# Kernel tuning notes

Measured on AMD Instinct MI355X. Metric: run time of the kernel, lower is better.

## Reference

```python
import numpy as np
import jax, jax.numpy as jnp
from jax import lax

D_MODEL = 2048
BATCH = 4
SEQ = 2048
DEPTH = 1

MEM_LEN = 256
NSA_HEADS = 16
NSA_GROUPS = 4
NSA_REP = NSA_HEADS // NSA_GROUPS
NSA_DK = 128
NSA_DV = 128
CMP_LEN = 32
CMP_STRIDE = 16
CMP_HIDDEN = 1024
SEL_LEN = 64
SEL_TOPK = 16
WIN = 512
WIN_QB = 128
SEL_QB = 32
RET_HEADS = 8
RET_DK = 128
RET_DV = 256
RET_CHUNK = 128
ROPE_BASE = 10000.0
X_HEADS = 4
X_DH = 128
D_FF = 4 * D_MODEL
EPS = 1e-6
NEG = -1e30
NSA_Q = NSA_HEADS * NSA_DK
NSA_KW = NSA_GROUPS * NSA_DK
NSA_VW = NSA_GROUPS * NSA_DV
NSA_GATE = NSA_HEADS * 3
RET_QK = RET_HEADS * RET_DK
RET_V = RET_HEADS * RET_DV
IN_SIZES = (NSA_Q, NSA_KW, NSA_VW, NSA_KW, NSA_VW, NSA_KW, NSA_VW, NSA_GATE,
            RET_QK, RET_QK, RET_V, RET_V, D_MODEL, D_MODEL)
IN_WIDTH = sum(IN_SIZES)


def rmsnorm(x, w):
    xf = x.astype(jnp.float32)
    y = xf * lax.rsqrt(jnp.mean(xf * xf, axis=-1, keepdims=True) + EPS)
    return (y * w.astype(jnp.float32)).astype(x.dtype)


def masked_softmax(s, mask):
    p = jax.nn.softmax(jnp.where(mask, s, NEG), axis=-1)
    return p * mask


def split_in(z):
    offs = np.cumsum(np.array(IN_SIZES))[:-1]
    return jnp.split(z, offs, axis=-1)


def nsa_compress(k, pe, w1, w2):
    B, T, G, d = k.shape
    n_cmp = (T - CMP_LEN) // CMP_STRIDE + 1
    idx = np.arange(n_cmp)[:, None] * CMP_STRIDE + np.arange(CMP_LEN)[None, :]
    blk = k[:, idx] + pe[None, None, :, None, :]
    blk = blk.transpose(0, 1, 3, 2, 4).reshape(B, n_cmp, G, CMP_LEN * d)
    return jax.nn.silu(blk @ w1) @ w2


def cmp_attention(q, kc, vc):
    T, n_cmp = q.shape[1], kc.shape[1]
    s = jnp.einsum('btgrd,bcgd->bgrtc', q, kc).astype(jnp.float32) * (NSA_DK ** -0.5)
    t = jnp.arange(T)
    end = jnp.arange(n_cmp) * CMP_STRIDE + CMP_LEN - 1
    mask = end[None, :] <= t[:, None]
    p = masked_softmax(s, mask)
    o = jnp.einsum('bgrtc,bcgd->btgrd', p.astype(vc.dtype), vc)
    return o, p


def select_blocks(p_cmp, T):
    n_cmp = p_cmp.shape[-1]
    n_sel = T // SEL_LEN
    cs = np.arange(n_cmp) * CMP_STRIDE
    js = np.arange(n_sel) * SEL_LEN
    ov = ((cs[:, None] < js[None, :] + SEL_LEN) & (cs[:, None] + CMP_LEN > js[None, :])).astype(np.float32)
    imp = jnp.einsum('bgrtc,cj->bgtj', p_cmp, jnp.asarray(ov))
    t = jnp.arange(T)
    cur = t // SEL_LEN
    j = jnp.arange(n_sel)
    forced = (j[None, :] == 0) | (j[None, :] == cur[:, None]) | (j[None, :] == cur[:, None] - 1)
    future = j[None, :] > cur[:, None]
    imp = jnp.where(forced, jnp.inf, jnp.where(future, -jnp.inf, imp))
    _, idx = lax.top_k(imp, min(SEL_TOPK, n_sel))
    return idx


def sel_attention(q, ks, vs, idx):
    B, T, G, R, d = q.shape
    dv = vs.shape[-1]
    n_sel = T // SEL_LEN
    n = idx.shape[-1]
    kb = ks.reshape(B, n_sel, SEL_LEN, G, d).transpose(0, 3, 1, 2, 4).reshape(B * G, n_sel, SEL_LEN, d)
    vb = vs.reshape(B, n_sel, SEL_LEN, G, dv).transpose(0, 3, 1, 2, 4).reshape(B * G, n_sel, SEL_LEN, dv)
    nq = T // SEL_QB
    qx = q.reshape(B, nq, SEL_QB, G, R, d).transpose(1, 0, 2, 3, 4, 5)
    ix = idx.reshape(B * G, nq, SEL_QB, n).transpose(1, 0, 2, 3)
    gather = jax.vmap(lambda tab, ii: tab[ii])

    def one(args):
        qb, ib, start = args
        kg = gather(kb, ib).reshape(B, G, SEL_QB, n * SEL_LEN, d)
        vg = gather(vb, ib).reshape(B, G, SEL_QB, n * SEL_LEN, dv)
        s = jnp.einsum('bqgrd,bgqkd->bgrqk', qb, kg).astype(jnp.float32) * (NSA_DK ** -0.5)
        tq = start + jnp.arange(SEL_QB)
        tk = (ib.reshape(B, G, SEL_QB, n)[..., None] * SEL_LEN + jnp.arange(SEL_LEN)).reshape(B, G, SEL_QB, n * SEL_LEN)
        mask = (tk <= tq[None, None, :, None])[:, :, None]
        p = masked_softmax(s, mask)
        return jnp.einsum('bgrqk,bgqkd->bqgrd', p.astype(vg.dtype), vg)

    o = lax.map(one, (qx, ix, jnp.arange(nq) * SEL_QB))
    return o.transpose(1, 0, 2, 3, 4, 5).reshape(B, T, G, R, dv)


def win_attention(q, kw, vw):
    B, T, G, R, d = q.shape
    nb = T // WIN_QB
    P = WIN // WIN_QB

    def band(x):
        xp = jnp.pad(x, ((0, 0), (WIN, 0), (0, 0), (0, 0))).reshape(B, nb + P, WIN_QB, G, x.shape[-1])
        return jnp.concatenate([xp[:, j:j + nb] for j in range(P + 1)], axis=2)

    kb, vb = band(kw), band(vw)
    qb = q.reshape(B, nb, WIN_QB, G, R, d)
    s = jnp.einsum('bnqgrd,bnkgd->bgrnqk', qb, kb).astype(jnp.float32) * (NSA_DK ** -0.5)
    blk = jnp.arange(nb)[:, None] * WIN_QB
    tq = blk + jnp.arange(WIN_QB)[None, :]
    tk = blk - WIN + jnp.arange((P + 1) * WIN_QB)[None, :]
    diff = tq[:, :, None] - tk[:, None, :]
    mask = (diff >= 0) & (diff < WIN) & (tk[:, None, :] >= 0)
    p = masked_softmax(s, mask)
    o = jnp.einsum('bgrnqk,bnkgd->bnqgrd', p.astype(vb.dtype), vb)
    return o.reshape(B, T, G, R, vw.shape[-1])


def rotary(x):
    T, d = x.shape[1], x.shape[-1]
    inv = ROPE_BASE ** (-jnp.arange(0, d, 2, dtype=jnp.float32) / d)
    ang = jnp.arange(T, dtype=jnp.float32)[:, None] * inv[None, :]
    cos, sin = jnp.cos(ang)[None, :, None, :], jnp.sin(ang)[None, :, None, :]
    xf = x.astype(jnp.float32)
    x1, x2 = xf[..., 0::2], xf[..., 1::2]
    return jnp.stack([x1 * cos - x2 * sin, x1 * sin + x2 * cos], axis=-1).reshape(xf.shape)


def retention(q, k, v, gn_w):
    B, T, H, dk = q.shape
    dv = v.shape[-1]
    C = RET_CHUNK
    nc = T // C
    qf = rotary(q)
    kf = rotary(k) * (dk ** -0.5)
    log_g = jnp.log1p(-jnp.exp2(-5.0 - jnp.arange(H, dtype=jnp.float32)))
    i = jnp.arange(C, dtype=jnp.float32)
    rel = i[:, None] - i[None, :]
    decay = jnp.where(rel >= 0, jnp.exp(log_g[:, None, None] * jnp.maximum(rel, 0.0)), 0.0)
    qc = qf.reshape(B, nc, C, H, dk)
    kc = kf.reshape(B, nc, C, H, dk)
    vc = v.astype(jnp.float32).reshape(B, nc, C, H, dv)
    s = jnp.einsum('bnchd,bnmhd->bhncm', qc, kc) * decay[:, None]
    o_intra = jnp.einsum('bhncm,bnmhe->bnche', s, vc)
    w_k = jnp.exp(log_g[:, None] * (C - 1 - i)[None, :])
    kv = jnp.einsum('bnmhd,bnmhe,hm->nbhde', kc, vc, w_k)
    g_chunk = jnp.exp(log_g * C)

    def step(state, kv_n):
        return state * g_chunk[None, :, None, None] + kv_n, state

    _, prev = lax.scan(step, jnp.zeros((B, H, dk, dv), jnp.float32), kv)
    w_q = jnp.exp(log_g[:, None] * (i + 1.0)[None, :])
    o_inter = jnp.einsum('bnchd,nbhde->bnche', qc, prev) * w_q.T[None, None, :, :, None]
    o = (o_intra + o_inter).reshape(B, T, H, dv)
    mu = jnp.mean(o, axis=-1, keepdims=True)
    var = jnp.mean(jnp.square(o - mu), axis=-1, keepdims=True)
    o = ((o - mu) * lax.rsqrt(var + EPS)).reshape(B, T, H * dv) * gn_w.astype(jnp.float32)
    return o.astype(v.dtype)


def hybrid_layer(h, mem, attn_norm_w, w_in, cmp_pe_k, cmp_w1_k, cmp_w2_k, cmp_pe_v, cmp_w1_v, cmp_w2_v,
                 w_a, ret_gn_w, w_b, w_out, x_norm_w, mem_norm_w, wq_x, wk_x, wv_x, wo_x,
                 mlp_norm_w, w_up, w_down):
    B, T, _ = h.shape
    G, R = NSA_GROUPS, NSA_REP
    n = rmsnorm(h, attn_norm_w)
    (q_n, k_c, v_c, k_s, v_s, k_w, v_w, g_nsa,
     q_r, k_r, v_r, g_r, gate_a, gate_b) = split_in(n @ w_in)
    q_n = q_n.reshape(B, T, G, R, NSA_DK)
    kv = lambda a, d: a.reshape(B, T, G, d)
    kc = nsa_compress(kv(k_c, NSA_DK), cmp_pe_k, cmp_w1_k, cmp_w2_k)
    vc = nsa_compress(kv(v_c, NSA_DV), cmp_pe_v, cmp_w1_v, cmp_w2_v)
    o_cmp, p_cmp = cmp_attention(q_n, kc, vc)
    idx = select_blocks(p_cmp, T)
    o_sel = sel_attention(q_n, kv(k_s, NSA_DK), kv(v_s, NSA_DV), idx)
    o_win = win_attention(q_n, kv(k_w, NSA_DK), kv(v_w, NSA_DV))
    g3 = jax.nn.sigmoid(g_nsa).reshape(B, T, G, R, 3)
    o_nsa = (g3[..., 0:1] * o_cmp + g3[..., 1:2] * o_sel + g3[..., 2:3] * o_win).reshape(B, T, NSA_HEADS * NSA_DV)
    o_ret = retention(q_r.reshape(B, T, RET_HEADS, RET_DK), k_r.reshape(B, T, RET_HEADS, RET_DK),
                      v_r.reshape(B, T, RET_HEADS, RET_DV), ret_gn_w)
    o_ret = jax.nn.silu(g_r) * o_ret
    merged = jax.nn.sigmoid(gate_a) * (o_nsa @ w_a) + jax.nn.sigmoid(gate_b) * (o_ret @ w_b)
    h = h + merged @ w_out
    nx = rmsnorm(h, x_norm_w)
    m = rmsnorm(mem, mem_norm_w)
    qx = (nx @ wq_x).reshape(B, T, X_HEADS, X_DH)
    kx = (m @ wk_x).reshape(B, m.shape[1], X_HEADS, X_DH)
    vx = (m @ wv_x).reshape(B, m.shape[1], X_HEADS, X_DH)
    sx = jnp.einsum('bthd,bmhd->bhtm', qx, kx).astype(jnp.float32) * (X_DH ** -0.5)
    px = jax.nn.softmax(sx, axis=-1).astype(vx.dtype)
    ox = jnp.einsum('bhtm,bmhd->bthd', px, vx).reshape(B, T, X_HEADS * X_DH)
    h = h + ox @ wo_x
    nm = rmsnorm(h, mlp_norm_w)
    h = h + jnp.square(jax.nn.relu(nm @ w_up)) @ w_down
    return h


def setup_inputs(seed: int = 0) -> dict:
    key = jax.random.key(seed)
    ks = iter(jax.random.split(key, 32))
    L = DEPTH
    f32 = jnp.float32

    def w(shape, fan_in):
        return jax.random.normal(next(ks), shape, f32) * (fan_in ** -0.5)

    def gain(shape):
        return 1.0 + 0.1 * jax.random.normal(next(ks), shape, f32)

    return {
        "x": jax.random.normal(next(ks), (BATCH, SEQ, D_MODEL), f32),
        "mem": jax.random.normal(next(ks), (BATCH, MEM_LEN, D_MODEL), f32),
        "attn_norm_w": gain((L, D_MODEL)),
        "w_in": w((L, D_MODEL, IN_WIDTH), D_MODEL),
        "cmp_pe_k": 0.02 * jax.random.normal(next(ks), (L, CMP_LEN, NSA_DK), f32),
        "cmp_w1_k": w((L, CMP_LEN * NSA_DK, CMP_HIDDEN), CMP_LEN * NSA_DK),
        "cmp_w2_k": w((L, CMP_HIDDEN, NSA_DK), CMP_HIDDEN),
        "cmp_pe_v": 0.02 * jax.random.normal(next(ks), (L, CMP_LEN, NSA_DV), f32),
        "cmp_w1_v": w((L, CMP_LEN * NSA_DV, CMP_HIDDEN), CMP_LEN * NSA_DV),
        "cmp_w2_v": w((L, CMP_HIDDEN, NSA_DV), CMP_HIDDEN),
        "w_a": w((L, NSA_HEADS * NSA_DV, D_MODEL), NSA_HEADS * NSA_DV),
        "ret_gn_w": gain((L, RET_V)),
        "w_b": w((L, RET_V, D_MODEL), RET_V),
        "w_out": w((L, D_MODEL, D_MODEL), D_MODEL),
        "x_norm_w": gain((L, D_MODEL)),
        "mem_norm_w": gain((L, D_MODEL)),
        "wq_x": w((L, D_MODEL, X_HEADS * X_DH), D_MODEL),
        "wk_x": w((L, D_MODEL, X_HEADS * X_DH), D_MODEL),
        "wv_x": w((L, D_MODEL, X_HEADS * X_DH), D_MODEL),
        "wo_x": w((L, X_HEADS * X_DH, D_MODEL), X_HEADS * X_DH),
# ... rest of the reference not shown
```

## Files before the change

kernel.hip:

```cpp
#include <hip/hip_runtime.h>
#include <hip/hip_cooperative_groups.h>
#include <cstdio>
namespace cg = cooperative_groups;

#ifndef ONE_LAUNCH
#define ONE_LAUNCH 1
#endif

#define DI __device__ __forceinline__
typedef unsigned short bfr;
using bf16x8 = __attribute__((ext_vector_type(8))) short;
using s16x4 = __attribute__((ext_vector_type(4))) short;
using f32x16 = __attribute__((ext_vector_type(16))) float;
using u32x4 = __attribute__((ext_vector_type(4))) unsigned;
#define MFMA(a, b, c) __builtin_amdgcn_mfma_f32_32x32x16_bf16((a), (b), (c), 0, 0, 0)

constexpr int DM = 2048, SEQ = 2048, NTOK = 8192;
constexpr int ZS = 15488;
constexpr int ZC_Q = 0, ZC_KC = 2048, ZC_VC = 2560, ZC_KS = 3072, ZC_VS = 3584, ZC_KW = 4096, ZC_VW = 4608,
              ZC_QR = 5120, ZC_KR = 6144, ZC_VR = 7168, ZC_GR = 9216, ZC_GA = 11264, ZC_GB = 13312, ZC_GN = 15360;
constexpr int NPHASE = 16;

constexpr int ZSP = 15616;
constexpr size_t SZ_WINT = (size_t)ZSP * 2048 * 2;
constexpr size_t SZ_ACT = (size_t)NTOK * 2048 * 2;
constexpr size_t OFF_WINT = 0;
constexpr size_t OFF_N = OFF_WINT + SZ_WINT;
constexpr size_t OFF_MERGED = OFF_WINT;
constexpr size_t OFF_ORET = OFF_N;
constexpr size_t OFF_WUPT = 0;
constexpr size_t OFF_WDOWNT = SZ_ACT;
constexpr size_t OFF_Z = OFF_N + SZ_ACT;
constexpr size_t SZ_Z = (size_t)NTOK * ZS * 2;
constexpr size_t OFF_HID = OFF_Z;
constexpr size_t OFF_H = OFF_Z + (size_t)NTOK * 8192 * 2;
constexpr size_t OFF_NX = OFF_H + (size_t)NTOK * 2048 * 4;
constexpr size_t OFF_QX = OFF_NX + SZ_ACT;
constexpr size_t OFF_OX = OFF_QX + (size_t)NTOK * 512 * 2;
static_assert(OFF_OX + (size_t)NTOK * 512 * 2 <= OFF_Z + SZ_Z, "alias overflow");
constexpr size_t OFF_ZC = OFF_Z + SZ_Z;
constexpr size_t OFF_MN = OFF_ZC + (size_t)NTOK * 2048 * 2;
constexpr size_t OFF_W1T = OFF_MN + (size_t)1024 * 2048 * 2;
constexpr size_t OFF_W2T = OFF_W1T + (size_t)2 * 1024 * 4096 * 2;
constexpr size_t OFF_WAT = OFF_W2T + (size_t)2 * 128 * 1024 * 2;
constexpr size_t OFF_WBT = OFF_WAT + (size_t)2048 * 2048 * 2;
constexpr size_t OFF_WOUTT = OFF_WBT + (size_t)2048 * 2048 * 2;
constexpr size_t OFF_WQT = OFF_WOUTT + (size_t)2048 * 2048 * 2;
constexpr size_t OFF_WKT = OFF_WQT + (size_t)512 * 2048 * 2;
constexpr size_t OFF_WVT = OFF_WKT + (size_t)512 * 2048 * 2;
constexpr size_t OFF_WOT = OFF_WVT + (size_t)512 * 2048 * 2;
constexpr size_t OFF_ROPE = OFF_WOT + (size_t)512 * 2048 * 2;
constexpr size_t OFF_HIDC = OFF_ROPE + (size_t)2048 * 64 * 8;
constexpr size_t OFF_KCVC = OFF_HIDC + (size_t)2 * 2048 * 1024 * 2;
constexpr size_t OFF_SELM = OFF_KCVC + (size_t)2 * 2048 * 128 * 2;
constexpr size_t OFF_ONSA = OFF_SELM + (size_t)16 * 2048 * 4;
constexpr size_t OFF_KX = OFF_ONSA + SZ_ACT;
constexpr size_t OFF_VX = OFF_KX + (size_t)1024 * 512 * 2;
constexpr size_t OFF_RSTAT = OFF_VX + (size_t)1024 * 512 * 2;
constexpr size_t OFF_CTR = OFF_RSTAT + (size_t)NTOK * 8 * 2 * 2 * 4;
constexpr size_t OFF_BAR = OFF_CTR + 256;
constexpr size_t BAR_BYTES = 16384;
constexpr size_t OFF_ROWSS = OFF_BAR + BAR_BYTES;
constexpr size_t WS_END = OFF_ROWSS + (size_t)2 * NTOK * 4;

struct Params {
  const float *x, *mem, *attn_norm_w, *w_in, *pe_k, *w1k, *w2k, *pe_v, *w1v, *w2v, *w_a, *gn_w, *w_b, *w_out, *x_norm_w,
      *mem_norm_w, *wq, *wk, *wv, *wo, *mlp_norm_w, *w_up, *w_down, *final_norm_w;
  float* out;
  char* ws;
  int ph_lo, ph_hi;
  int dbg, pad;
};

constexpr int NTHR = 512;
constexpr int SMEM_BYTES = 131072;
__device__ const float ROPE_INV[64] = {1.0f, 0.865964353f, 0.749894261f, 0.649381638f, 0.562341332f, 0.486967534f, 0.421696514f, 0.365174115f, 0.316227764f, 0.273841977f, 0.237137377f, 0.2053525f, 0.177827939f, 0.153992653f, 0.133352131f, 0.115478203f, 0.100000001f, 0.0865964293f, 0.0749894157f, 0.0649381652f, 0.0562341325f, 0.0486967526f, 0.0421696529f, 0.0365174115f, 0.0316227749f, 0.0273841973f, 0.0237137377f, 0.0205352511f, 0.0177827943f, 0.0153992651f, 0.0133352149f, 0.0115478206f, 0.00999999978f, 0.00865964312f, 0.00749894185f, 0.00649381615f, 0.00562341325f, 0.00486967526f, 0.00421696482f, 0.00365174119f, 0.00316227763f, 0.00273841969f, 0.00237137359f, 0.00205352483f, 0.00177827943f, 0.00153992651f, 0.00133352145f, 0.0011547819f, 0.00100000005f, 0.000865964335f, 0.000749894243f, 0.000649381662f, 0.000562341302f, 0.000486967532f, 0.000421696517f, 0.000365174143f, 0.000316227757f, 0.000273841957f, 0.00023713737f, 0.00020535251f, 0.00017782794f, 0.000153992645f, 0.00013335215f, 0.0001154782f};

DI unsigned pack2(float a, float b) {
  typedef float f2 __attribute__((ext_vector_type(2)));
  typedef __bf16 b2 __attribute__((ext_vector_type(2)));
  f2 v = {a, b};
  b2 r = __builtin_convertvector(v, b2);
  return __builtin_bit_cast(unsigned, r);
}
DI float bflo(unsigned u) { return __uint_as_float(u << 16); }
DI float bfhi(unsigned u) { return __uint_as_float(u & 0xffff0000u); }
DI void st_bf4(bfr* p, float a, float b, float c, float d) {
  uint2 v; v.x = pack2(a, b); v.y = pack2(c, d);
  *(uint2*)p = v;
}
DI float wave_sum(float v) {
#pragma unroll
  for (int o = 32; o > 0; o >>= 1) v += __shfl_xor(v, o);
  return v;
}
DI float sigmoidf_(float x) { return __builtin_amdgcn_rcpf(1.f + __expf(-x)); }
DI int crow(int i, int h) { return (i & 3) + 8 * (i >> 2) + 4 * h; }
DI bf16x8 pack8(const f32x16& x, int s) {
  unsigned a = pack2(x[8 * s], x[8 * s + 1]), b = pack2(x[8 * s + 2], x[8 * s + 3]), c = pack2(x[8 * s + 4], x[8 * s + 5]),
           d = pack2(x[8 * s + 6], x[8 * s + 7]);
  typedef unsigned u4 __attribute__((ext_vector_type(4)));
  u4 v = {a, b, c, d};
  return __builtin_bit_cast(bf16x8, v);
}
DI s16x4 tr_read(const bfr* p) {
  return __builtin_amdgcn_ds_read_tr16_b64_v4i16((__attribute__((address_space(3))) s16x4*)(p));
}

// ... 425 lines not shown
    jlo = (t0 - 511 > 0 ? t0 - 511 : 0) >> 6;
    jhi = tb;
  } else if (MODE == MODE_SEL) {
    const int tb = 31 - (item >> 4), bg = item & 15;
    b = bg >> 2; grp = bg & 3; t0 = tb * 64; tq0 = t0 + 32 * (w >> 2); head = grp * 4 + (w & 3);
    qbase = z + (size_t)(b * SEQ + tq0) * ZS + ZC_Q + head * 128; ldq = ZS;
    kbase = z + (size_t)(b * SEQ) * ZS + ZC_KS + grp * 128;
    vbase = z + (size_t)(b * SEQ) * ZS + ZC_VS + grp * 128;
    ldk = ZS;
    jlo = 0;
    jhi = tb;
    const unsigned* sm = (const unsigned*)(ws + OFF_SELM) + (b * 4 + grp) * SEQ;
    selm = sm[tq0 + r];
    unsigned u = sm[t0 + lane];
#pragma unroll
    for (int o = 32; o > 0; o >>= 1) u |= (unsigned)__shfl_xor((int)u, o);
    umask = (unsigned)__builtin_amdgcn_readfirstlane((int)u);
    umask &= (jhi >= 31) ? 0xffffffffu : ((1u << (jhi + 1)) - 1u);
  } else if (MODE == MODE_X) {
    const int tb = item >> 4, bh = item & 15;
    b = bh >> 2; head = bh & 3; t0 = tb * 256; tq0 = t0 + 32 * w;
    qbase = (const bfr*)(ws + OFF_QX) + (size_t)(b * SEQ + tq0) * 512 + head * 128; ldq = 512;
    kbase = (const bfr*)(ws + OFF_KX) + (size_t)(b * 256) * 512 + head * 128;
    vbase = (const bfr*)(ws + OFF_VX) + (size_t)(b * 256) * 512 + head * 128;
    ldk = 512;
    jlo = 0; jhi = 3;
  } else {
    const int tb = 7 - (item >> 6), rest = item & 63;
    b = rest >> 4; head = (rest >> 1) & 7; vh = rest & 1; t0 = tb * 256; tq0 = t0 + 32 * w;
    qbase = z + (size_t)(b * SEQ + tq0) * ZS + ZC_QR + head * 128; ldq = ZS;
    kbase = z + (size_t)(b * SEQ) * ZS + ZC_KR + head * 128;
    vbase = z + (size_t)(b * SEQ) * ZS + ZC_VR + head * 256 + vh * 128;
    ldk = ZS;
    jlo = 0; jhi = 4 * tb + 3;
  }
  const int tq = tq0 + r;

  f32x16 o[4];
#pragma unroll
  for (int dt = 0; dt < 4; ++dt)
#pragma unroll
    for (int i = 0; i < 16; ++i) o[dt][i] = 0.f;
  float m_run = -INFINITY, l_run = 0.f;
  float lg = 0.f;
  float rf[16];
  if (MODE == MODE_RET) {
    lg = log1pf(-exp2f(-5.f - (float)head)) * 1.4426950408889634f;
#pragma unroll
    for (int i = 0; i < 16; ++i) rf[i] = __builtin_amdgcn_exp2f(-lg * (float)crow(i, h));
  }

  u32x4 kreg[2], vreg[2];
  auto gload = [&](int j) {
    const int k0 = j * 64;
#pragma unroll
    for (int i = 0; i < 2; ++i) {
      const int c = tid + 512 * i, row = c >> 4, cc = c & 15;
      kreg[i] = *(const u32x4*)(kbase + (size_t)(k0 + row) * ldk + cc * 8);
      vreg[i] = *(const u32x4*)(vbase + (size_t)(k0 + row) * ldk + cc * 8);
    }
  };
  auto swrite = [&]() {
#pragma unroll
    for (int i = 0; i < 2; ++i) {
      const int c = tid + 512 * i, row = c >> 4, cc = c & 15;
      *(u32x4*)(Ks + row * KP + cc * 8) = kreg[i];
      *(u32x4*)(Vs + row * VP + cc * 8) = vreg[i];
    }
  };
  auto next_j = [&](int j) -> int {
    if (MODE == MODE_SEL) {
      const unsigned rem = (j >= 31) ? 0u : (umask & ~((2u << j) - 1u));
      return rem ? (__builtin_ctz(rem)) : 64;
    }
    return j + 1;
  };
  int j = jlo;
  if (MODE == MODE_SEL) j = __builtin_ctz(umask);
  gload(j);
  __syncthreads();
  {
    u32x4 qreg[8];
#pragma unroll
    for (int i = 0; i < 8; ++i) {
      const int c = lane + 64 * i, row = c >> 4, cc = c & 15;
      qreg[i] = *(const u32x4*)(qbase + (size_t)row * ldq + cc * 8);
    }
#pragma unroll
    for (int i = 0; i < 8; ++i) {
      const int c = lane + 64 * i, row = c >> 4, cc = c & 15;
      *(u32x4*)(Qw + row * KP + cc * 8) = qreg[i];
    }
  }
  const float csc = 0.08838834764831845f * 1.4426950408889634f;
  const int q4 = (lane & 15) >> 2, p4 = lane & 3, blk = (lane >> 4) & 1;
  bool first = true;
#pragma unroll 1
  while (j <= jhi) {
    if (!first) __syncthreads();
    first = false;
    swrite();
    __syncthreads();
    const int jn = next_j(j);
    if (jn <= jhi) gload(jn);
    const int k0 = j * 64;
    if (MODE == MODE_RET && k0 > tq0 + 31) { j = jn; continue; }
    bf16x8 pf[2][2];
    if (MODE == MODE_RET) {
#pragma unroll
      for (int sub = 0; sub < 2; ++sub) {
        f32x16 sx;
#pragma unroll
        for (int i = 0; i < 16; ++i) sx[i] = 0.f;
#pragma unroll
        for (int s = 0; s < 8; ++s) {
          const bf16x8 kf = *(const bf16x8*)(Ks + (32 * sub + r) * KP + 16 * s + 8 * h);
          const bf16x8 qf = *(const bf16x8*)(Qw + r * KP + 16 * s + 8 * h);
          sx = MFMA(kf, qf, sx);
        }
        {
          const int dq = tq - (k0 + 32 * sub);
          const float cf = __builtin_amdgcn_exp2f(lg * (float)dq);
#pragma unroll
          for (int i = 0; i < 16; ++i) sx[i] = (crow(i, h) <= dq) ? sx[i] * (cf * rf[i]) : 0.f;
        }
        pf[sub][0] = pack8(sx, 0);
        pf[sub][1] = pack8(sx, 1);
      }
// ... 86 lines not shown
        bfr* dst = orow + 32 * dt + 8 * g + 4 * h;
        float a = o[dt][4 * g] * sc, bb = o[dt][4 * g + 1] * sc, c = o[dt][4 * g + 2] * sc, d = o[dt][4 * g + 3] * sc;
        if (MODE == MODE_SEL) {
          const uint2 old = *(const uint2*)dst;
          a += bflo(old.x); bb += bfhi(old.x); c += bflo(old.y); d += bfhi(old.y);
        }
        st_bf4(dst, a, bb, c, d);
      }
  } else if (MODE == MODE_X) {
    const float inv = 1.f / l_run;
    bfr* orow = (bfr*)(ws + OFF_OX) + mrow * 512 + head * 128;
#pragma unroll
    for (int dt = 0; dt < 4; ++dt)
#pragma unroll
      for (int g = 0; g < 4; ++g)
        st_bf4(orow + 32 * dt + 8 * g + 4 * h, o[dt][4 * g] * inv, o[dt][4 * g + 1] * inv, o[dt][4 * g + 2] * inv,
               o[dt][4 * g + 3] * inv);
  } else {
    float sm = 0.f, sq = 0.f;
#pragma unroll
    for (int dt = 0; dt < 4; ++dt)
#pragma unroll
      for (int i = 0; i < 16; ++i) { sm += o[dt][i]; sq += o[dt][i] * o[dt][i]; }
    sm += __shfl_xor(sm, 32);
    sq += __shfl_xor(sq, 32);
    if (h == 0) *(float2*)((float*)(ws + OFF_RSTAT) + ((mrow * 8 + head) * 2 + vh) * 2) = make_float2(sm, sq);
    bfr* orow = (bfr*)(ws + OFF_ORET) + mrow * 2048 + head * 256 + vh * 128;
#pragma unroll
    for (int dt = 0; dt < 4; ++dt)
#pragma unroll
      for (int g = 0; g < 4; ++g)
        st_bf4(orow + 32 * dt + 8 * g + 4 * h, o[dt][4 * g], o[dt][4 * g + 1], o[dt][4 * g + 2], o[dt][4 * g + 3]);
  }
}

DI void ret_finish_row(const Params& p, int row, const int t) {
  char* ws = p.ws;
  const bfr* z = (const bfr*)(ws + OFF_Z);
  const int col = t * 8, head = t >> 5;
  const float4 st = *(const float4*)((const float*)(ws + OFF_RSTAT) + ((size_t)row * 8 + head) * 4);
  const float mu = (st.x + st.z) * (1.f / 256.f);
  const float var = fmaxf((st.y + st.w) * (1.f / 256.f) - mu * mu, 0.f);
  const float rstd = rsqrtf(var + 1e-6f);
  bfr* op = (bfr*)(ws + OFF_ORET) + (size_t)row * 2048 + col;
  const u32x4 ov = *(const u32x4*)op;
  const u32x4 gv = *(const u32x4*)(z + (size_t)row * ZS + ZC_GR + col);
  const float4 w0 = *(const float4*)(p.gn_w + col), w1 = *(const float4*)(p.gn_w + col + 4);
  u32x4 res;
  res[0] = pack2((bflo(ov[0]) - mu) * rstd * w0.x * bflo(gv[0]), (bfhi(ov[0]) - mu) * rstd * w0.y * bfhi(gv[0]));
  res[1] = pack2((bflo(ov[1]) - mu) * rstd * w0.z * bflo(gv[1]), (bfhi(ov[1]) - mu) * rstd * w0.w * bfhi(gv[1]));
  res[2] = pack2((bflo(ov[2]) - mu) * rstd * w1.x * bflo(gv[2]), (bfhi(ov[2]) - mu) * rstd * w1.y * bfhi(gv[2]));
  res[3] = pack2((bflo(ov[3]) - mu) * rstd * w1.z * bflo(gv[3]), (bfhi(ov[3]) - mu) * rstd * w1.w * bfhi(gv[3]));
  *(u32x4*)op = res;
}

DI void ret_finish_rows4(const Params& p, int row0, const int t) {
  char* ws = p.ws;
  const bfr* z = (const bfr*)(ws + OFF_Z);
  const int col = t * 8, head = t >> 5;
  float4 st[4];
  u32x4 ov[4], gv[4];
#pragma unroll
  for (int q = 0; q < 4; ++q) {
    const size_t row = (size_t)(row0 + 2 * q);
    st[q] = *(const float4*)((const float*)(ws + OFF_RSTAT) + (row * 8 + head) * 4);
    ov[q] = *(const u32x4*)((const bfr*)(ws + OFF_ORET) + row * 2048 + col);
// ... 168 lines not shown
    for (int e = 0; e < 4; ++e)
      if (rank[e] < 16 && 4 * jg + e <= cur) bits |= 1u << (4 * jg + e);
    bits |= (unsigned)__shfl_xor((int)bits, 1);
    bits |= (unsigned)__shfl_xor((int)bits, 2);
    bits |= (unsigned)__shfl_xor((int)bits, 4);
    if (jg == 0) ((unsigned*)(ws + OFF_SELM))[(b * 4 + grp) * SEQ + t0 + i] = bits;
  }
  __syncthreads();
}

DI int grab(unsigned* ctr, int* slot, const int tid) {
  __syncthreads();
  if (tid == 0) *slot = (int)atomicAdd(ctr, 1u);
  __syncthreads();
  return *slot;
}

DI void run_phase(const Params& p0, int ph, char* smem, int* slot, const int wave_s, const int rep) {
  char* ws = p0.ws;
  asm volatile("" : "+s"(ws));
  Params p = p0;
  p.ws = ws;
  p.dbg = rep;
  const int G = gridDim.x;
  int bid = blockIdx.x;
  int tid = wave_s * 64 + (int)__builtin_amdgcn_mbcnt_hi(~0u, __builtin_amdgcn_mbcnt_lo(~0u, 0u));
  asm volatile("" : "+s"(bid));
  asm volatile("" : "+v"(tid));
  bfr* z = (bfr*)(ws + OFF_Z);
  unsigned* ctr = (unsigned*)(ws + OFF_CTR) + rep * 8;
  switch (ph) {
    case 0: {
      if (bid == 0 && tid < 64) ((unsigned*)(ws + OFF_CTR))[tid] = 0u;
      for (int i = bid * NTHR + tid; i < 2 * NTOK; i += G * NTHR) ((float*)(ws + OFF_ROWSS))[i] = 0.f;
      int tot = 0;
      for (int j = 0; j < 3; ++j) tot += tjob_tiles(j);
      const int n_norm = 1024 + 128, n_rope = 256;
      tr_run(p, 0, bid, G, tot, (float*)smem, tid);
      for (int it = tot + bid; it < tot + n_norm + n_rope; it += G) {
        if (it < tot + n_norm) {
          const int row = (it - tot) * 8 + (tid >> 6);
          if (row < NTOK) rmsnorm_row(p.x + (size_t)row * 2048, p.attn_norm_w, (bfr*)(ws + OFF_N) + (size_t)row * 2048, nullptr, tid);
          else rmsnorm_row(p.mem + (size_t)(row - NTOK) * 2048, p.mem_norm_w, (bfr*)(ws + OFF_MN) + (size_t)(row - NTOK) * 2048, nullptr, tid);
        } else {
          const int e = (it - tot - n_norm) * 512 + tid;
          const int t = e >> 6, i = e & 63;
          const float ang = (float)t * ROPE_INV[i];
          const float kk = rintf(ang * 0.15915494309189535f);
          float rr = fmaf(-kk, 6.2831854820251465f, ang);
          rr = fmaf(-kk, -1.7484555e-7f, rr);
          const float fr = rr * 0.15915494309189535f;
          ((float2*)(ws + OFF_ROPE))[e] = make_float2(__builtin_amdgcn_cosf(fr), __builtin_amdgcn_sinf(fr));
        }
      }
    } break;
    case 1: {
      {
        bfr* zcb = (bfr*)(ws + OFF_ZC);
        const float* rope = (const float*)(ws + OFF_ROPE);
        gemm8_phase(smem, (const bfr*)(ws + OFF_N), (const bfr*)(ws + OFF_WINT), 2048, 32 * 61, G, bid, tid,
          [&](const f32x4 (&acc)[2][2][4][2], int m0, int n0, int wr, int wc, int fr, int fq) {
            if (n0 < ZC_KC || (n0 >= ZC_KS && n0 < ZC_QR) || (n0 >= ZC_VR && n0 < ZC_GR)) {
              epi8_foreach(acc, m0, n0, wr, wc, fr, fq, [&](int m, int n, const f32x4& v0, const f32x4& v1) { st_bf8(z + (size_t)m * ZS + n, v0, v1); });
            } else if (n0 < ZC_KS) {
              const float* pe = (n0 < ZC_VC) ? p.pe_k : p.pe_v;
              epi8_foreach(acc, m0, n0, wr, wc, fr, fq, [&](int m, int n, const f32x4& v0, const f32x4& v1) {
                const int t = m & 2047, dd = n & 127;
// ... 52 lines not shown
            bfr* dstb = (bfr*)(ws + (which ? OFF_VX : OFF_KX));
            gemm_epi<1>(acc, m0, n0, tid, [&](int m, int n, float a, float b, float c, float d) { st_bf4(dstb + (size_t)m * 512 + n, a, b, c, d); });
          }
          int tot2 = 0;
          for (int j = 3; j < 12; ++j) tot2 += tjob_tiles(j);
          tr_run(p, 3, sb_, nshort, tot2, (float*)smem, tid);
        }
      }
    } break;
    case 2: {
      for (int it = grab(ctr + 0, slot, tid); it < 64; it = grab(ctr + 0, slot, tid)) {
        const int which = it >> 5, mt = (it & 31) >> 2, nt = it & 3;
        const int m0 = mt * 256, n0 = nt * 256;
        f32x16 acc[2][4];
        acc_zero<2>(acc);
        struct GatherA {
          const bfr* base; int m0;
          DI int rowoff(int row) const {
            const int R = m0 + row;
            const int bb = R >> 9, g = (R >> 7) & 3;
            int c = R & 127; c = c > 126 ? 126 : c;
            return (bb * SEQ + c * 16) * 2048 + g * 128;
          }
          DI int koff(int kk) const { const int l = kk >> 7; return l * 2048 + ((l >> 4) << 10) + (kk & 127); }
        };
        GatherA af{(const bfr*)(ws + OFF_ZC) + which * 512, m0};
        PlainPtr bf{(const bfr*)(ws + OFF_W1T) + (size_t)which * 1024 * 4096 + (size_t)n0 * 4096, 4096};
        gemm_main<2>(acc, af, bf, 64, smem, tid);
        bfr* hid = (bfr*)(ws + OFF_HIDC) + (size_t)which * 2048 * 1024;
        gemm_epi<2>(acc, m0, n0, tid, [&](int m, int n, float a, float b, float c, float d) {
          st_bf4(hid + (size_t)m * 1024 + n, a * sigmoidf_(a), b * sigmoidf_(b), c * sigmoidf_(c), d * sigmoidf_(d));
        });
      }
      for (int it = grab(ctr + 1, slot, tid); it < 1024; it = grab(ctr + 1, slot, tid)) {
        if (it < 512) attn_item<MODE_RET>(p, it, smem, tid);
        else attn_item<MODE_WIN>(p, it - 512, smem, tid);
      }
    } break;
    case 3: {
      for (int it = bid; it < 16 + NTOK / 8; it += G) {
        if (it >= 16) { ret_finish_rows4(p, (it - 16) * 8 + (tid >> 8), tid & 255); continue; }
        const int which = it >> 3, mt = it & 7;
        const int m0 = mt * 256;
        f32x16 acc[1][4];
        acc_zero<1>(acc);
        PlainPtr af{(const bfr*)(ws + OFF_HIDC) + (size_t)which * 2048 * 1024 + (size_t)m0 * 1024, 1024};
        PlainPtr bf{(const bfr*)(ws + OFF_W2T) + (size_t)which * 128 * 1024, 1024};
        gemm_main<1>(acc, af, bf, 16, smem, tid);
        bfr* dstb = (bfr*)(ws + OFF_KCVC) + (size_t)which * 2048 * 128;
        gemm_epi<1>(acc, m0, 0, tid, [&](int m, int n, float a, float b, float c, float d) { st_bf4(dstb + (size_t)m * 128 + n, a, b, c, d); });
      }
    } break;
    case 4: {
      for (int it = bid; it < 512; it += G) cmp_item(p, it, smem, tid);
    } break;
    case 5: {
      for (int it = grab(ctr + 2, slot, tid); it < 512; it = grab(ctr + 2, slot, tid)) attn_item<MODE_SEL>(p, it, smem, tid);
    } break;
    case 6: {
      bfr* mg = (bfr*)(ws + OFF_MERGED);
      gemm8_phase(smem, (const bfr*)(ws + OFF_ONSA), (const bfr*)(ws + OFF_WAT), 2048, 32 * 8, G, bid, tid,
        [&](const f32x4 (&acc)[2][2][4][2], int m0, int n0, int wr, int wc, int fr, int fq) {
          epi8_foreach(acc, m0, n0, wr, wc, fr, fq, [&](int m, int n, const f32x4& v0, const f32x4& v1) {
            const u32x4 ga = *(const u32x4*)(z + (size_t)m * ZS + ZC_GA + n);
            f32x4 a0 = {bflo(ga[0]) * v0[0], bfhi(ga[0]) * v0[1], bflo(ga[1]) * v0[2], bfhi(ga[1]) * v0[3]};
            f32x4 a1 = {bflo(ga[2]) * v1[0], bfhi(ga[2]) * v1[1], bflo(ga[3]) * v1[2], bfhi(ga[3]) * v1[3]};
            st_bf8(mg + (size_t)m * 2048 + n, a0, a1);
          });
        });
      gemm8_phase(smem, (const bfr*)(ws + OFF_ORET), (const bfr*)(ws + OFF_WBT), 2048, 32 * 8, G, bid, tid,
        [&](const f32x4 (&acc)[2][2][4][2], int m0, int n0, int wr, int wc, int fr, int fq) {
          epi8_foreach(acc, m0, n0, wr, wc, fr, fq, [&](int m, int n, const f32x4& v0, const f32x4& v1) {
            const u32x4 gb = *(const u32x4*)(z + (size_t)m * ZS + ZC_GB + n);
            bfr* dst = mg + (size_t)m * 2048 + n;
            const u32x4 old = *(const u32x4*)dst;
            f32x4 a0 = {bflo(old[0]) + bflo(gb[0]) * v0[0], bfhi(old[0]) + bfhi(gb[0]) * v0[1], bflo(old[1]) + bflo(gb[1]) * v0[2], bfhi(old[1]) + bfhi(gb[1]) * v0[3]};
            f32x4 a1 = {bflo(old[2]) + bflo(gb[2]) * v1[0], bfhi(old[2]) + bfhi(gb[2]) * v1[1], bflo(old[3]) + bflo(gb[3]) * v1[2], bfhi(old[3]) + bfhi(gb[3]) * v1[3]};
            st_bf8(dst, a0, a1);
          });
        });
    } break;
    case 7: {
      gemm8_phase(smem, (const bfr*)(ws + OFF_MERGED), (const bfr*)(ws + OFF_WOUTT), 2048, 32 * 8, G, bid, tid,
        [&](const f32x4 (&acc)[2][2][4][2], int m0, int n0, int wr, int wc, int fr, int fq) {
          epi8_resid(acc, m0, n0, wr, wc, fr, fq, p.x, (float*)(ws + OFF_H), (bfr*)(ws + OFF_NX), (float*)(ws + OFF_ROWSS));
        });
    } break;
// ... 57 lines not shown
      const float* hbuf = (const float*)(ws + OFF_H);
      gemm8_phase(smem, (const bfr*)(ws + OFF_HID), (const bfr*)(ws + OFF_WDOWNT), 8192, 32 * 8, G, bid, tid,
        [&](const f32x4 (&acc)[2][2][4][2], int m0, int n0, int wr, int wc, int fr, int fq) {
          epi8_foreach(acc, m0, n0, wr, wc, fr, fq, [&](int m, int n, const f32x4& v0, const f32x4& v1) {
            const float* sp = hbuf + (size_t)m * 2048 + n;
            const f32x4 x0 = *(const f32x4*)sp, x1 = *(const f32x4*)(sp + 4);
            float* dp = p.out + (size_t)m * 2048 + n;
            *(f32x4*)dp = x0 + v0; *(f32x4*)(dp + 4) = x1 + v1;
          });
        });
    } break;
    case 15: {
      for (int it = bid; it < 1024; it += G) {
        const int row = it * 8 + (tid >> 6);
        rmsnorm_row(p.out + (size_t)row * 2048, p.final_norm_w, nullptr, p.out + (size_t)row * 2048, tid);
      }
    } break;
    default: break;
  }
}

#define XB_TMO      128
#define XB_XCNT(j)  (256  + 64 * (j))
#define XB_XSUB(j)  (1280 + 64 * (j))
#define XB_XGEN(j)  (2304 + 64 * (j))
#define XB_TOP      3328
#define XB_TOPGEN   3392
#define XB_SPIN_CAP (1u << 18)
DI unsigned xb_ld(unsigned* p) { return __hip_atomic_load(p, __ATOMIC_RELAXED, __HIP_MEMORY_SCOPE_AGENT); }
DI unsigned xb_add(unsigned* p, unsigned v) { return __hip_atomic_fetch_add(p, v, __ATOMIC_RELAXED, __HIP_MEMORY_SCOPE_AGENT); }
DI unsigned xb_xcc_id() { return (unsigned)__builtin_amdgcn_s_getreg((3 << 11) | 20) & 0xFu; }
#define XB_SPIN(cond, bar) do { unsigned _sp = 0; while (cond) { __builtin_amdgcn_s_sleep(1); \
    if ((++_sp & 255u) == 0u) { if (xb_ld(&(bar)[XB_TMO])) break; if (_sp > XB_SPIN_CAP) { atomicAdd(&(bar)[XB_TMO], 1u); break; } } } } while (0)
struct XcdBarrier { unsigned* bar; unsigned x; volatile unsigned* st; };
DI XcdBarrier xcd_barrier_post(unsigned* bar, volatile unsigned* st) {
  XcdBarrier b; b.bar = bar; b.x = xb_xcc_id(); b.st = st;
  if (threadIdx.x == 0) (void)xb_add(&bar[XB_XCNT(b.x)], 1u);
  return b;
}
DI void xcd_barrier_complete(unsigned* bar, unsigned x, unsigned& nloc, unsigned& nx) {
  const unsigned Gt = gridDim.x * gridDim.y * gridDim.z;
  unsigned sum, cnt, mine, sp = 0u;
  for (;;) {
    sum = 0u; cnt = 0u; mine = 0u;
#pragma unroll
    for (unsigned j = 0; j < 16; ++j) { const unsigned c = xb_ld(&bar[XB_XCNT(j)]); sum += c; cnt += (c > 0u) ? 1u : 0u; mine = (j == x) ? c : mine; }
    if (sum == Gt) break;
    __builtin_amdgcn_s_sleep(1);
    if ((++sp & 255u) == 0u) { if (xb_ld(&bar[XB_TMO])) break; if (sp > XB_SPIN_CAP) { atomicAdd(&bar[XB_TMO], 1u); break; } }
  }
  nloc = mine > 0u ? mine : 1u; nx = cnt > 0u ? cnt : 1u;
}
DI void xcd_barrier(const XcdBarrier& b) {
  asm volatile("s_waitcnt vmcnt(0)" ::: "memory");
  __syncthreads();
  if (threadIdx.x == 0) {
    unsigned* bar = b.bar;
    __builtin_amdgcn_s_waitcnt(0);
    unsigned nloc = b.st[0], nx = b.st[1];
    if (nloc == 0u) { xcd_barrier_complete(bar, b.x, nloc, nx); b.st[0] = nloc; b.st[1] = nx; }
    const unsigned old = xb_add(&bar[XB_XSUB(b.x)], 1u);
    const unsigned gen = old / nloc;
    if (old + 1u == (gen + 1u) * nloc) {
      __builtin_amdgcn_fence(__ATOMIC_RELEASE, "agent");
      asm volatile("s_waitcnt vmcnt(0)" ::: "memory");
      const unsigned og = xb_add(&bar[XB_TOP], 1u);
      const unsigned tg = og / nx;
      if (og + 1u == (tg + 1u) * nx) xb_add(&bar[XB_TOPGEN], 1u);
      else XB_SPIN(xb_ld(&bar[XB_TOPGEN]) == tg, bar);
      __builtin_amdgcn_fence(__ATOMIC_ACQUIRE, "agent");
      xb_add(&bar[XB_XGEN(b.x)], 1u);
      asm volatile("s_waitcnt vmcnt(0)" ::: "memory");
    } else {
      XB_SPIN(xb_ld(&bar[XB_XGEN(b.x)]) == gen, bar);
      __builtin_amdgcn_fence(__ATOMIC_ACQUIRE, "agent");
      asm volatile("s_waitcnt vmcnt(0)" ::: "memory");
    }
  }
  __syncthreads();
}

__global__ void __launch_bounds__(512, 2) mega(Params p) {
  extern __shared__ __attribute__((aligned(1024))) char smem[];
  __shared__ int slot;
  __shared__ unsigned xb_st[4];
  cg::grid_group grid = cg::this_grid();
  const int wave_s = __builtin_amdgcn_readfirstlane((int)(threadIdx.x >> 6));
  if (threadIdx.x < 4) xb_st[threadIdx.x] = 0u;
  __syncthreads();
  const XcdBarrier xb = xcd_barrier_post((unsigned*)(p.ws + OFF_BAR), xb_st);
  for (int ph = p.ph_lo; ph < p.ph_hi; ++ph) {
    if (ph == 8 || ph == 12) continue;
    run_phase(p, ph, smem, &slot, wave_s, 0);
#ifdef PROBE_PH
    if (ph == PROBE_PH)
      for (int rep = 1; rep <= PROBE_N; ++rep) { xcd_barrier(xb); run_phase(p, ph, smem, &slot, wave_s, rep); }
#endif
    if (ph + 1 < p.ph_hi) {
      if (p.dbg == 12345) grid.sync();
      xcd_barrier(xb);
    }
  }
}

extern "C" void kernel_launch(void* const* d_in, const int* in_sizes, int n_in, void* d_out, int out_size, void* d_ws,
                              size_t ws_size, hipStream_t stream) {
  static int grid_blocks = 0;
  if (!grid_blocks) {
    int dev = 0, cus = 0, per_cu = 0;
    (void)hipGetDevice(&dev);
    (void)hipDeviceGetAttribute(&cus, hipDeviceAttributeMultiprocessorCount, dev);
    (void)hipFuncSetAttribute((const void*)mega, hipFuncAttributeMaxDynamicSharedMemorySize, SMEM_BYTES);
    (void)hipOccupancyMaxActiveBlocksPerMultiprocessor(&per_cu, mega, NTHR, SMEM_BYTES);
    if (per_cu < 1) per_cu = 1;
    if (per_cu > 1) per_cu = 1;
    grid_blocks = cus * per_cu;
    grid_blocks &= ~7;
    if (ws_size < WS_END || n_in != 24) { fprintf(stderr, "kernel_launch: ws %zu < %zu or n_in %d\n", ws_size, (size_t)WS_END, n_in); grid_blocks = -1; }
  }
  if (grid_blocks < 0) return;
  Params p{};
  const float** pp = (const float**)&p;
  for (int i = 0; i < 24; ++i) pp[i] = (const float*)d_in[i];
  p.out = (float*)d_out;
  p.ws = (char*)d_ws;
#if ONE_LAUNCH
  p.ph_lo = 0; p.ph_hi = NPHASE;
  (void)hipMemsetAsync((char*)d_ws + OFF_BAR, 0, BAR_BYTES, stream);
  void* args[] = {&p};
  hipError_t e = hipLaunchCooperativeKernel((void*)mega, dim3(grid_blocks), dim3(NTHR), args, SMEM_BYTES, stream);
  if (e != hipSuccess) fprintf(stderr, "cooperative launch failed: %s (grid %d)\n", hipGetErrorString(e), grid_blocks);
#else
  for (int ph = 0; ph < NPHASE; ++ph) {
// ... 6 lines not shown
```

Measured before the change: 1.941 ms.

## Compute retention chunkwise via per-chunk KV states instead of full causal scan

Retention attention no longer scans every earlier key block for each query tile. A new phase-2 item computes a decay-weighted K^T V state per 256-token chunk into the dead w_in^T region. In phase 3 each retention tile sums the decayed states of earlier chunks into shared memory and applies them to Q with MFMA, then runs intra-chunk attention over its own four blocks only. Retention work and the row-finish step move to later phases, the barrier's shared state is restructured, and shared memory grows. This trades quadratic work for an extra fp32 state buffer, a serial sum over prior chunks, and bf16 rounding of the summed state.

```diff
diff --git a/kernel.hip b/kernel.hip
--- a/kernel.hip
+++ b/kernel.hip
@@ -27,6 +27,8 @@
 constexpr size_t OFF_WINT = 0;
 constexpr size_t OFF_N = OFF_WINT + SZ_WINT;
 constexpr size_t OFF_MERGED = OFF_WINT;
+constexpr size_t OFF_RKV = OFF_WINT;
+static_assert((size_t)224 * 128 * 256 * 4 <= SZ_WINT, "retention KV buffer must fit the dead w_in^T region");
 constexpr size_t OFF_ORET = OFF_N;
 constexpr size_t OFF_WUPT = 0;
 constexpr size_t OFF_WDOWNT = SZ_ACT;
@@ -73,7 +75,7 @@
 };
 
 constexpr int NTHR = 512;
-constexpr int SMEM_BYTES = 131072;
+constexpr int SMEM_BYTES = 139264;
 __device__ const float ROPE_INV[64] = {1.0f, 0.865964353f, 0.749894261f, 0.649381638f, 0.562341332f, 0.486967534f, 0.421696514f, 0.365174115f, 0.316227764f, 0.273841977f, 0.237137377f, 0.2053525f, 0.177827939f, 0.153992653f, 0.133352131f, 0.115478203f, 0.100000001f, 0.0865964293f, 0.0749894157f, 0.0649381652f, 0.0562341325f, 0.0486967526f, 0.0421696529f, 0.0365174115f, 0.0316227749f, 0.0273841973f, 0.0237137377f, 0.0205352511f, 0.0177827943f, 0.0153992651f, 0.0133352149f, 0.0115478206f, 0.00999999978f, 0.00865964312f, 0.00749894185f, 0.00649381615f, 0.00562341325f, 0.00486967526f, 0.00421696482f, 0.00365174119f, 0.00316227763f, 0.00273841969f, 0.00237137359f, 0.00205352483f, 0.00177827943f, 0.00153992651f, 0.00133352145f, 0.0011547819f, 0.00100000005f, 0.000865964335f, 0.000749894243f, 0.000649381662f, 0.000562341302f, 0.000486967532f, 0.000421696517f, 0.000365174143f, 0.000316227757f, 0.000273841957f, 0.00023713737f, 0.00020535251f, 0.00017782794f, 0.000153992645f, 0.00013335215f, 0.0001154782f};
 
 DI unsigned pack2(float a, float b) {
@@ -565,7 +567,7 @@
     kbase = z + (size_t)(b * SEQ) * ZS + ZC_KR + head * 128;
     vbase = z + (size_t)(b * SEQ) * ZS + ZC_VR + head * 256 + vh * 128;
     ldk = ZS;
-    jlo = 0; jhi = 4 * tb + 3;
+    jlo = 4 * tb; jhi = 4 * tb + 3;
   }
   const int tq = tq0 + r;
 
@@ -627,6 +629,44 @@
   }
   const float csc = 0.08838834764831845f * 1.4426950408889634f;
   const int q4 = (lane & 15) >> 2, p4 = lane & 3, blk = (lane >> 4) & 1;
+  if (MODE == MODE_RET) {
+    const int c = t0 >> 8;
+    if (c > 0) {
+      bfr* Sb = Vs + 64 * VP + 8 * 32 * KP;
+      const float* kvb = (const float*)(ws + OFF_RKV) + (size_t)((b * 8 + head) * 7) * (128 * 256) + vh * 128;
+      const float g256 = __builtin_amdgcn_exp2f(lg * 256.f);
+#pragma unroll 2
+      for (int i = 0; i < 8; ++i) {
+        const int e4 = tid + 512 * i, d = e4 >> 5, ec = (e4 & 31) * 4;
+        f32x4 sum = {0.f, 0.f, 0.f, 0.f};
+        float fac = 1.f;
+        for (int jj = c - 1; jj >= 0; --jj) {
+          const f32x4 kv = *(const f32x4*)(kvb + (size_t)jj * (128 * 256) + d * 256 + ec);
+          sum += kv * fac;
+          fac *= g256;
+        }
+        st_bf4(Sb + d * KP + ec, sum[0], sum[1], sum[2], sum[3]);
+      }
+      __syncthreads();
+#pragma unroll
+      for (int s = 0; s < 8; ++s) {
+        const bf16x8 qf = *(const bf16x8*)(Qw + r * KP + 16 * s + 8 * h);
+#pragma unroll
+        for (int dt = 0; dt < 4; ++dt) {
+          const bfr* sp = Sb + (16 * s + 8 * h + q4) * KP + 32 * dt + 16 * blk + 4 * p4;
+          const s16x4 lo = tr_read(sp);
+          const s16x4 hi = tr_read(sp + 4 * KP);
+          const bf16x8 sf = __builtin_shufflevector(lo, hi, 0, 1, 2, 3, 4, 5, 6, 7);
+          o[dt] = MFMA(sf, qf, o[dt]);
+        }
+      }
+      const float fq_ = __builtin_amdgcn_exp2f(lg * (float)(tq - t0 + 1));
+#pragma unroll
+      for (int dt = 0; dt < 4; ++dt)
+#pragma unroll
+        for (int i = 0; i < 16; ++i) o[dt][i] *= fq_;
+    }
+  }
   bool first = true;
 #pragma unroll 1
   while (j <= jhi) {
@@ -779,6 +819,83 @@
       for (int g = 0; g < 4; ++g)
         st_bf4(orow + 32 * dt + 8 * g + 4 * h, o[dt][4 * g], o[dt][4 * g + 1], o[dt][4 * g + 2], o[dt][4 * g + 3]);
   }
+}
+
+DI void retkv_item(const Params& p, int item, char* smem, const int tid) {
+  constexpr int VPW = 264;
+  bfr* Kt = (bfr*)smem;
+  bfr* Vt = Kt + 64 * KP;
+  const int w = tid >> 6, lane = tid & 63, r = lane & 31, h = lane >> 5;
+  const int c = item % 7, bh = item / 7, b = bh >> 3, head = bh & 7;
+  char* ws = p.ws;
+  const bfr* z = (const bfr*)(ws + OFF_Z);
+  const bfr* kbase = z + (size_t)(b * SEQ + 256 * c) * ZS + ZC_KR + head * 128;
+  const bfr* vbase = z + (size_t)(b * SEQ + 256 * c) * ZS + ZC_VR + head * 256;
+  const float lg = log1pf(-exp2f(-5.f - (float)head)) * 1.4426950408889634f;
+  const int dtile = w & 3, ehalf = w >> 2;
+  const int q4 = (lane & 15) >> 2, p4 = lane & 3, blk = (lane >> 4) & 1;
+  f32x16 acc[4];
+#pragma unroll
+  for (int et = 0; et < 4; ++et)
+#pragma unroll
+    for (int i = 0; i < 16; ++i) acc[et][i] = 0.f;
+  float wj[8];
+#pragma unroll
+  for (int j = 0; j < 8; ++j) wj[j] = __builtin_amdgcn_exp2f(-lg * (float)j);
+#pragma unroll 1
+  for (int t = 0; t < 4; ++t) {
+    u32x4 kr[2], vr[4];
+#pragma unroll
+    for (int i = 0; i < 2; ++i) {
+      const int ch = tid + 512 * i, row = ch >> 4, cc = ch & 15;
+      kr[i] = *(const u32x4*)(kbase + (size_t)(64 * t + row) * ZS + cc * 8);
+    }
+#pragma unroll
+    for (int i = 0; i < 4; ++i) {
+      const int ch = tid + 512 * i, row = ch >> 5, cc = ch & 31;
+      vr[i] = *(const u32x4*)(vbase + (size_t)(64 * t + row) * ZS + cc * 8);
+    }
+    __syncthreads();
+#pragma unroll
+    for (int i = 0; i < 2; ++i) {
+      const int ch = tid + 512 * i, row = ch >> 4, cc = ch & 15;
+      *(u32x4*)(Kt + row * KP + cc * 8) = kr[i];
+    }
+#pragma unroll
+    for (int i = 0; i < 4; ++i) {
+      const int ch = tid + 512 * i, row = ch >> 5, cc = ch & 31;
+      *(u32x4*)(Vt + row * VPW + cc * 8) = vr[i];
+    }
+    __syncthreads();
+#pragma unroll
+    for (int st = 0; st < 4; ++st) {
+      const int m0 = 16 * st + 8 * h;
+      const bfr* kp = Kt + (m0 + q4) * KP + 32 * dtile + 16 * blk + 4 * p4;
+      const s16x4 klo = tr_read(kp);
+      const s16x4 khi = tr_read(kp + 4 * KP);
+      typedef unsigned u4_ __attribute__((ext_vector_type(4)));
+      const u4_ ku = __builtin_bit_cast(u4_, __builtin_shufflevector(klo, khi, 0, 1, 2, 3, 4, 5, 6, 7));
+      const float wb = __builtin_amdgcn_exp2f(lg * (float)(255 - 64 * t - m0));
+      u4_ ks;
+#pragma unroll
+      for (int k = 0; k < 4; ++k) ks[k] = pack2(bflo(ku[k]) * (wb * wj[2 * k]), bfhi(ku[k]) * (wb * wj[2 * k + 1]));
+      const bf16x8 af = __builtin_bit_cast(bf16x8, ks);
+#pragma unroll
+      for (int et = 0; et < 4; ++et) {
+        const bfr* vp = Vt + (m0 + q4) * VPW + 128 * ehalf + 32 * et + 16 * blk + 4 * p4;
+        const s16x4 vlo = tr_read(vp);
+        const s16x4 vhi = tr_read(vp + 4 * VPW);
+        const bf16x8 vf = __builtin_shufflevector(vlo, vhi, 0, 1, 2, 3, 4, 5, 6, 7);
+        acc[et] = MFMA(af, vf, acc[et]);
+      }
+    }
+  }
+  float* kv = (float*)(ws + OFF_RKV) + (size_t)item * (128 * 256);
+#pragma unroll
+  for (int et = 0; et < 4; ++et)
+#pragma unroll
+    for (int i = 0; i < 16; ++i) kv[(32 * dtile + crow(i, h)) * 256 + 128 * ehalf + 32 * et + r] = acc[et][i];
+  __syncthreads();
 }
 
 DI void ret_finish_row(const Params& p, int row, const int t) {
@@ -1013,7 +1130,7 @@
   switch (ph) {
     case 0: {
       if (bid == 0 && tid < 64) ((unsigned*)(ws + OFF_CTR))[tid] = 0u;
-      for (int i = bid * NTHR + tid; i < 2 * NTOK; i += G * NTHR) ((float*)(ws + OFF_ROWSS))[i] = 0.f;
+      if (bid < (2 * NTOK) / NTHR) ((float*)(ws + OFF_ROWSS))[bid * NTHR + tid] = 0.f;
       int tot = 0;
       for (int j = 0; j < 3; ++j) tot += tjob_tiles(j);
       const int n_norm = 1024 + 128, n_rope = 256;
@@ -1132,14 +1249,11 @@
           st_bf4(hid + (size_t)m * 1024 + n, a * sigmoidf_(a), b * sigmoidf_(b), c * sigmoidf_(c), d * sigmoidf_(d));
         });
       }
-      for (int it = grab(ctr + 1, slot, tid); it < 1024; it = grab(ctr + 1, slot, tid)) {
-        if (it < 512) attn_item<MODE_RET>(p, it, smem, tid);
-        else attn_item<MODE_WIN>(p, it - 512, smem, tid);
-      }
+      for (int it = grab(ctr + 6, slot, tid); it < 224; it = grab(ctr + 6, slot, tid)) retkv_item(p, it, smem, tid);
+      for (int it = grab(ctr + 1, slot, tid); it < 512; it = grab(ctr + 1, slot, tid)) attn_item<MODE_WIN>(p, it, smem, tid);
     } break;
     case 3: {
-      for (int it = bid; it < 16 + NTOK / 8; it += G) {
-        if (it >= 16) { ret_finish_rows4(p, (it - 16) * 8 + (tid >> 8), tid & 255); continue; }
+      for (int it = bid; it < 16; it += G) {
         const int which = it >> 3, mt = it & 7;
         const int m0 = mt * 256;
         f32x16 acc[1][4];
@@ -1150,9 +1264,11 @@
         bfr* dstb = (bfr*)(ws + OFF_KCVC) + (size_t)which * 2048 * 128;
         gemm_epi<1>(acc, m0, 0, tid, [&](int m, int n, float a, float b, float c, float d) { st_bf4(dstb + (size_t)m * 128 + n, a, b, c, d); });
       }
+      for (int it = grab(ctr + 5, slot, tid); it < 512; it = grab(ctr + 5, slot, tid)) attn_item<MODE_RET>(p, it, smem, tid);
     } break;
     case 4: {
       for (int it = bid; it < 512; it += G) cmp_item(p, it, smem, tid);
+      for (int it = bid; it < NTOK / 8; it += G) ret_finish_rows4(p, it * 8 + (tid >> 8), tid & 255);
     } break;
     case 5: {
       for (int it = grab(ctr + 2, slot, tid); it < 512; it = grab(ctr + 2, slot, tid)) attn_item<MODE_SEL>(p, it, smem, tid);
@@ -1276,8 +1392,10 @@
 DI unsigned xb_xcc_id() { return (unsigned)__builtin_amdgcn_s_getreg((3 << 11) | 20) & 0xFu; }
 #define XB_SPIN(cond, bar) do { unsigned _sp = 0; while (cond) { __builtin_amdgcn_s_sleep(1); \
     if ((++_sp & 255u) == 0u) { if (xb_ld(&(bar)[XB_TMO])) break; if (_sp > XB_SPIN_CAP) { atomicAdd(&(bar)[XB_TMO], 1u); break; } } } } while (0)
-struct XcdBarrier { unsigned* bar; unsigned x; volatile unsigned* st; };
-DI XcdBarrier xcd_barrier_post(unsigned* bar, volatile unsigned* st) {
+typedef __attribute__((address_space(3))) volatile unsigned lds_vu;
+struct XcdBarrier { unsigned* bar; unsigned x; lds_vu* st; };
+DI lds_vu* xb_words() { __shared__ unsigned xbw[4]; return (lds_vu*)xbw; }
+DI XcdBarrier xcd_barrier_post(unsigned* bar, lds_vu* st) {
   XcdBarrier b; b.bar = bar; b.x = xb_xcc_id(); b.st = st;
   if (threadIdx.x == 0) (void)xb_add(&bar[XB_XCNT(b.x)], 1u);
   return b;
@@ -1295,10 +1413,12 @@
   }
   nloc = mine > 0u ? mine : 1u; nx = cnt > 0u ? cnt : 1u;
 }
-DI void xcd_barrier(const XcdBarrier& b) {
+DI void xcd_barrier(unsigned* bar_in, const int wave_s) {
+  lds_vu* st_in = xb_words();
+  XcdBarrier b; b.bar = bar_in; b.st = st_in; b.x = xb_xcc_id();
   asm volatile("s_waitcnt vmcnt(0)" ::: "memory");
   __syncthreads();
-  if (threadIdx.x == 0) {
+  if (wave_s == 0 && __builtin_amdgcn_mbcnt_hi(~0u, __builtin_amdgcn_mbcnt_lo(~0u, 0u)) == 0u) {
     unsigned* bar = b.bar;
     __builtin_amdgcn_s_waitcnt(0);
     unsigned nloc = b.st[0], nx = b.st[1];
@@ -1327,22 +1447,21 @@
 __global__ void __launch_bounds__(512, 2) mega(Params p) {
   extern __shared__ __attribute__((aligned(1024))) char smem[];
   __shared__ int slot;
-  __shared__ unsigned xb_st[4];
   cg::grid_group grid = cg::this_grid();
   const int wave_s = __builtin_amdgcn_readfirstlane((int)(threadIdx.x >> 6));
-  if (threadIdx.x < 4) xb_st[threadIdx.x] = 0u;
+  if (p.dbg == 12345) grid.sync();
+  if (threadIdx.x < 4) xb_words()[threadIdx.x] = 0u;
   __syncthreads();
-  const XcdBarrier xb = xcd_barrier_post((unsigned*)(p.ws + OFF_BAR), xb_st);
+  (void)xcd_barrier_post((unsigned*)(p.ws + OFF_BAR), xb_words());
   for (int ph = p.ph_lo; ph < p.ph_hi; ++ph) {
     if (ph == 8 || ph == 12) continue;
     run_phase(p, ph, smem, &slot, wave_s, 0);
 #ifdef PROBE_PH
     if (ph == PROBE_PH)
-      for (int rep = 1; rep <= PROBE_N; ++rep) { xcd_barrier(xb); run_phase(p, ph, smem, &slot, wave_s, rep); }
+      for (int rep = 1; rep <= PROBE_N; ++rep) { xcd_barrier((unsigned*)(p.ws + OFF_BAR), wave_s); run_phase(p, ph, smem, &slot, wave_s, rep); }
 #endif
     if (ph + 1 < p.ph_hi) {
-      if (p.dbg == 12345) grid.sync();
-      xcd_barrier(xb);
+      xcd_barrier((unsigned*)(p.ws + OFF_BAR), wave_s);
     }
   }
 }
```

New measurement: 1.892 ms. -2.5%, faster.
